# Kernel optimization log

Hardware: AMD Instinct MI355X
Metric: run time of the kernel (lower is better)

The kernel has to match this reference:

```python
import jax
import jax.numpy as jnp
from jax import lax
import numpy as np

D_MODEL = 1024
BATCH = 2
SEQ = 16384
DEPTH = 2

GRID_W = 64
CTX_LEN = 256

FNET_GROUPS = 4
FNET_GROUP_DIM = 128
FNET_WIDTH = FNET_GROUPS * FNET_GROUP_DIM

NA_HEADS = 8
NA_HEAD_DIM = 64
NA_WIDTH = NA_HEADS * NA_HEAD_DIM
NA_KH = 8
NA_KW = 16
NA_SCALE = NA_HEAD_DIM ** -0.5

MLA_HEADS = 8
MLA_Q_LORA = 256
MLA_KV_LORA = 128
MLA_NOPE_DIM = 64
MLA_ROPE_DIM = 32
MLA_V_DIM = 64
MLA_WIDTH = MLA_HEADS * MLA_V_DIM
MLA_SCALE = (MLA_NOPE_DIM + MLA_ROPE_DIM) ** -0.5
ATTN_BLOCK = 128
ROPE_BASE = 10000.0

N_BRANCH = 3
BRANCH_DIM = 512

FFN_HIDDEN = -(-8 * D_MODEL // (3 * 256)) * 256

NORM_EPS = 1e-5
DEEPNORM_ALPHA = (2 * DEPTH) ** 0.25
DEEPNORM_BETA = (8 * DEPTH) ** -0.25

IN_SIZES = (FNET_WIDTH, NA_WIDTH, NA_WIDTH, NA_WIDTH, MLA_Q_LORA, MLA_KV_LORA, MLA_ROPE_DIM, N_BRANCH * D_MODEL)
IN_DIM = int(sum(IN_SIZES))
IN_OFFSETS = [int(v) for v in np.cumsum(IN_SIZES)[:-1]]


def layer_norm(x, g, b):
    xf = x.astype(jnp.float32)
    mu = jnp.mean(xf, axis=-1, keepdims=True)
    var = jnp.mean(jnp.square(xf - mu), axis=-1, keepdims=True)
    y = (xf - mu) * lax.rsqrt(var + NORM_EPS) * g.astype(jnp.float32) + b.astype(jnp.float32)
    return y.astype(x.dtype)


def rms_norm(x, g):
    xf = x.astype(jnp.float32)
    y = xf * lax.rsqrt(jnp.mean(jnp.square(xf), axis=-1, keepdims=True) + NORM_EPS) * g.astype(jnp.float32)
    return y.astype(x.dtype)


def rope_tables(n):
    t = jnp.arange(n, dtype=jnp.int32)
    rows = (t // GRID_W).astype(jnp.float32)
    cols = (t % GRID_W).astype(jnp.float32)
    n_freq = MLA_ROPE_DIM // 4
    inv_freq = ROPE_BASE ** (-jnp.arange(n_freq, dtype=jnp.float32) / n_freq)
    ang = jnp.concatenate([rows[:, None] * inv_freq, cols[:, None] * inv_freq], axis=-1)
    return jnp.cos(ang), jnp.sin(ang)


def axial_rope(x, cos, sin):
    xf = x.astype(jnp.float32)
    half = x.shape[-1] // 2
    x1, x2 = xf[..., :half], xf[..., half:]
    return jnp.concatenate([x1 * cos - x2 * sin, x2 * cos + x1 * sin], axis=-1).astype(x.dtype)


def split_heads(z, n_heads):
    b, n, w = z.shape
    return z.reshape(b, n, n_heads, w // n_heads)


def fourier_mix(z):
    b, n, _ = z.shape
    zg = z.reshape(b, n, FNET_GROUPS, FNET_GROUP_DIM).astype(jnp.float32)
    y = jnp.fft.fft2(zg, axes=(1, 3), norm='ortho').real
    return y.reshape(b, n, FNET_WIDTH).astype(z.dtype)


def softmax_attend(q, k, v, scale):
    s = jnp.einsum('bqhd,bkhd->bhqk', q, k, preferred_element_type=jnp.float32) * scale
    p = jax.nn.softmax(s, axis=-1).astype(v.dtype)
    return jnp.einsum('bhqk,bkhd->bqhd', p, v)


def blocked_attend(q, k, v, scale):
    b, n, h, dq = q.shape
    qb = q.reshape(b, n // ATTN_BLOCK, ATTN_BLOCK, h, dq).transpose(1, 0, 2, 3, 4)
    out = lax.map(lambda qi: softmax_attend(qi, k, v, scale), qb)
    return out.transpose(1, 0, 2, 3, 4).reshape(b, n, h, v.shape[-1])


def neighbourhood_attention(q, k, v, k_ctx, v_ctx, rpb, n_rows):
    b, n, h, dh = q.shape
    kh = min(NA_KH, n_rows)
    kw = NA_KW
    qg = q.reshape(b, n_rows, GRID_W, h, dh).transpose(1, 0, 2, 3, 4)
    kg = k.reshape(b, n_rows, GRID_W, h, dh)
    vg = v.reshape(b, n_rows, GRID_W, h, dh)
    cols = jnp.arange(GRID_W, dtype=jnp.int32)
    col_start = jnp.clip(cols - kw // 2, 0, GRID_W - kw)
    col_idx = col_start[:, None] + jnp.arange(kw, dtype=jnp.int32)
    dc = col_idx - cols[:, None] + (NA_KW - 1)
    rpb_c = rpb.astype(jnp.float32)[:, :, dc]
    n_loc = kh * kw

    def row_fn(args):
        r, q_r = args
        rs = jnp.clip(r - kh // 2, 0, n_rows - kh)
        k_rows = lax.dynamic_slice_in_dim(kg, rs, kh, axis=1)
        v_rows = lax.dynamic_slice_in_dim(vg, rs, kh, axis=1)
        k_win = k_rows[:, :, col_idx]
        v_win = v_rows[:, :, col_idx]
        dr = rs + jnp.arange(kh, dtype=jnp.int32) - r + (NA_KH - 1)
        bias = jnp.take(rpb_c, dr, axis=1).transpose(0, 2, 1, 3)
        s_loc = jnp.einsum('bwhd,bkwjhd->bhwkj', q_r, k_win, preferred_element_type=jnp.float32) * NA_SCALE + bias[None]
        s_ctx = jnp.einsum('bwhd,bchd->bhwc', q_r, k_ctx, preferred_element_type=jnp.float32) * NA_SCALE
        s = jnp.concatenate([s_loc.reshape(b, h, GRID_W, n_loc), s_ctx], axis=-1)
        p = jax.nn.softmax(s, axis=-1).astype(v.dtype)
        p_loc = p[..., :n_loc].reshape(b, h, GRID_W, kh, kw)
        p_ctx = p[..., n_loc:]
        return (jnp.einsum('bhwkj,bkwjhd->bwhd', p_loc, v_win)
                + jnp.einsum('bhwc,bchd->bwhd', p_ctx, v_ctx))

    out = lax.map(row_fn, (jnp.arange(n_rows, dtype=jnp.int32), qg))
    return out.transpose(1, 0, 2, 3, 4).reshape(b, n, h * dh)


def mla_queries(cq, g_q, w_uq, w_qr, rope):
    b, n, _ = cq.shape
    cq = rms_norm(cq, g_q)
    q_nope = (cq @ w_uq).reshape(b, n, MLA_HEADS, MLA_NOPE_DIM)
    q_rope = (cq @ w_qr).reshape(b, n, MLA_HEADS, MLA_ROPE_DIM)
    if rope is not None:
        q_rope = axial_rope(q_rope, rope[0][:, None, :], rope[1][:, None, :])
    return jnp.concatenate([q_nope, q_rope], axis=-1)


def mla_keys_values(ckv, kr, g_kv, w_uk, w_uv, rope):
    b, n, _ = ckv.shape
    ckv = rms_norm(ckv, g_kv)
    k_nope = (ckv @ w_uk).reshape(b, n, MLA_HEADS, MLA_NOPE_DIM)
    v = (ckv @ w_uv).reshape(b, n, MLA_HEADS, MLA_V_DIM)
    if rope is not None:
        kr = axial_rope(kr, rope[0], rope[1])
    k_rope = jnp.broadcast_to(kr[:, :, None, :], (b, n, MLA_HEADS, MLA_ROPE_DIM))
    return jnp.concatenate([k_nope, k_rope], axis=-1), v


def merge_branches(ys, g, w_branch, w_out):
    b, n, _ = g.shape
    y = jnp.stack(ys, axis=2)
    proj = jnp.einsum('bngi,gio->bngo', y, w_branch)
    gate = jax.nn.sigmoid(g.reshape(b, n, N_BRANCH, D_MODEL).astype(jnp.float32)).astype(proj.dtype)
    return jnp.sum(gate * proj, axis=2) @ w_out


def mixer(h, hc, lp, rope, n_rows, need_ctx):
    b, n, _ = h.shape
    f, nq, nk, nv, cq, ckv, kr, g = jnp.split(h @ lp['w_in'], IN_OFFSETS, axis=-1)
    fc, nqc, nkc, nvc, cqc, ckvc, krc, gc = jnp.split(hc @ lp['w_in'], IN_OFFSETS, axis=-1)
    na_kc, na_vc = split_heads(nkc, NA_HEADS), split_heads(nvc, NA_HEADS)
    mla_kc, mla_vc = mla_keys_values(ckvc, krc, lp['g_kv'], lp['w_uk'], lp['w_uv'], None)
    y_f = fourier_mix(f)
    y_na = neighbourhood_attention(split_heads(nq, NA_HEADS), split_heads(nk, NA_HEADS), split_heads(nv, NA_HEADS),
                                   na_kc, na_vc, lp['rpb'], n_rows)
    mla_k, mla_v = mla_keys_values(ckv, kr, lp['g_kv'], lp['w_uk'], lp['w_uv'], rope)
    mla_q = mla_queries(cq, lp['g_q'], lp['w_uq'], lp['w_qr'], rope)
    y_mla = blocked_attend(mla_q, jnp.concatenate([mla_kc, mla_k], axis=1),
                           jnp.concatenate([mla_vc, mla_v], axis=1), MLA_SCALE).reshape(b, n, MLA_WIDTH)
    out = merge_branches([y_f, y_na, y_mla], g, lp['w_branch'], lp['w_out'])
    if not need_ctx:
        return out, None
    n_ctx = hc.shape[1]
    yc_f = fourier_mix(fc)
    yc_na = softmax_attend(split_heads(nqc, NA_HEADS), na_kc, na_vc, NA_SCALE).reshape(b, n_ctx, NA_WIDTH)
    mla_qc = mla_queries(cqc, lp['g_q'], lp['w_uq'], lp['w_qr'], None)
    yc_mla = softmax_attend(mla_qc, mla_kc, mla_vc, MLA_SCALE).reshape(b, n_ctx, MLA_WIDTH)
    out_c = merge_branches([yc_f, yc_na, yc_mla], gc, lp['w_branch'], lp['w_out'])
    return out, out_c


def swiglu(h, w_gate, w_up, w_down):
    return (jax.nn.silu(h @ w_gate) * (h @ w_up)) @ w_down


def setup_inputs(seed: int = 0) -> dict:
    key = jax.random.key(seed)
    ks = jax.random.split(key, 32)

    def nrm(k, shape, scale):
        return jax.random.normal(k, shape, dtype=jnp.float32) * scale

    L, D, F = DEPTH, D_MODEL, FFN_HIDDEN
    return {
        'x': nrm(ks[0], (BATCH, SEQ, D), 1.0),
        'c': nrm(ks[1], (BATCH, D), 1.0),
        'ctx': nrm(ks[2], (BATCH, CTX_LEN, D), 1.0),
        'c_ctx': nrm(ks[3], (D,), 1.0),
        'ln_in_g': 1.0 + nrm(ks[4], (D,), 0.02),
        'ln_in_b': nrm(ks[5], (D,), 0.02),
        'w_mod': nrm(ks[6], (L, D, 6 * D), 0.1 * D ** -0.5),
        'b_mod': nrm(ks[7], (L, 6 * D), 0.02),
        'w_in': nrm(ks[8], (L, D, IN_DIM), D ** -0.5),
        'mla_q_norm_g': 1.0 + nrm(ks[9], (L, MLA_Q_LORA), 0.02),
        'mla_kv_norm_g': 1.0 + nrm(ks[10], (L, MLA_KV_LORA), 0.02),
        'w_uq': nrm(ks[11], (L, MLA_Q_LORA, MLA_HEADS * MLA_NOPE_DIM), MLA_Q_LORA ** -0.5),
        'w_qr': nrm(ks[12], (L, MLA_Q_LORA, MLA_HEADS * MLA_ROPE_DIM), MLA_Q_LORA ** -0.5),
        'w_uk': nrm(ks[13], (L, MLA_KV_LORA, MLA_HEADS * MLA_NOPE_DIM), MLA_KV_LORA ** -0.5),
        'w_uv': nrm(ks[14], (L, MLA_KV_LORA, MLA_HEADS * MLA_V_DIM), MLA_KV_LORA ** -0.5),
        'na_rpb': nrm(ks[15], (L, NA_HEADS, 2 * NA_KH - 1, 2 * NA_KW - 1), 0.1),
        'w_branch': nrm(ks[16], (L, N_BRANCH, BRANCH_DIM, D), BRANCH_DIM ** -0.5),
        'w_out': nrm(ks[17], (L, D, D), DEEPNORM_BETA * D ** -0.5),
        'ln1_g': 1.0 + nrm(ks[18], (L, D), 0.02),
        'ln1_b': nrm(ks[19], (L, D), 0.02),
        'ln2_g': 1.0 + nrm(ks[20], (L, D), 0.02),
        'ln2_b': nrm(ks[21], (L, D), 0.02),
        'w_ffn_gate': nrm(ks[22], (L, D, F), D ** -0.5),
        'w_ffn_up': nrm(ks[23], (L, D, F), D ** -0.5),
        'w_ffn_down': nrm(ks[24], (L, F, D), DEEPNORM_BETA * F ** -0.5),
    }


def reference(x, c, ctx, c_ctx, ln_in_g, ln_in_b, w_mod, b_mod, w_in, mla_q_norm_g, mla_kv_norm_g,
              w_uq, w_qr, w_uk, w_uv, na_rpb, w_branch, w_out, ln1_g, ln1_b, ln2_g, ln2_b,
              w_ffn_gate, w_ffn_up, w_ffn_down):
    n = x.shape[1]
    n_rows = n // GRID_W
    rope = rope_tables(n)
    x_lat = layer_norm(x, ln_in_g, ln_in_b)
    x_ctx = layer_norm(ctx, ln_in_g, ln_in_b)
    silu_c = jax.nn.silu(c)
    silu_cc = jax.nn.silu(c_ctx)
    for l in range(DEPTH):
        last = l == DEPTH - 1
        lp = {'w_in': w_in[l], 'g_q': mla_q_norm_g[l], 'g_kv': mla_kv_norm_g[l], 'w_uq': w_uq[l],
# ... rest of the reference not shown
```

## Files before the change

### kernel.hip

```cpp
#include <hip/hip_runtime.h>
#include <hip/hip_cooperative_groups.h>
#include <stdint.h>
#include <cstdio>
namespace cg = cooperative_groups;

#ifndef COOP
#define COOP 1
#endif

typedef __attribute__((ext_vector_type(8))) short bf16x8;
typedef __attribute__((ext_vector_type(4))) short bf16x4;
typedef __attribute__((ext_vector_type(16))) float f32x16;
typedef unsigned short u16;
typedef __attribute__((ext_vector_type(4))) unsigned int u32x4;

constexpr int D = 1024;
constexpr int NBATCH = 2;
constexpr int SEQ = 16384;
constexpr int CTXL = 256;
constexpr int KPB = SEQ + CTXL;
constexpr int T = NBATCH * KPB;
constexpr int NRT = T / 128;
constexpr int FH = 2816;
constexpr int IN_DIM = 5536;
// ... 582 lines not shown
  const int nQ = NRT * 6, nKV = NRT * 8, nFA = 1024 * 2, nKR = NRT;
  const int total = nQ + nKV + nFA + nKR;
  for (int t = bid; t < total; t += nb) {
    if (t < nQ) {
      const int rt = t / 6, ct = t - rt * 6;
      const int row0 = rt * 128, b = row0 / KPB, kk0 = row0 - b * KPB;
      row_rms(LAT + (size_t)row0 * 512, 512, 256, rs);
      f32x16 acc[2][2];
      zero_acc(acc);
      gemm_core(acc, wsp<u16>(p, O_WUQ) + (size_t)ct * 128 * 256, 256, LAT + (size_t)row0 * 512, 512, 256, smem);
      u16* QM = wsp<u16>(p, O_QM);
      if (ct < 4) {
#pragma unroll
        for (int i = 0; i < 2; i++)
#pragma unroll
          for (int j = 0; j < 2; j++)
#pragma unroll
            for (int g = 0; g < 4; g++) {
              const int rl = wn_ * 64 + j * 32 + r_;
              const int col = ct * 128 + wm_ * 64 + i * 32 + 8 * g + 4 * hh_;
              const int h = col >> 6, d = col & 63;
              const float sc = rs[rl] * MLA_SCALE_L2;
              uint2 o;
              o.x = pack2(acc[i][j][4 * g] * sc, acc[i][j][4 * g + 1] * sc);
              o.y = pack2(acc[i][j][4 * g + 2] * sc, acc[i][j][4 * g + 3] * sc);
              *(uint2*)(QM + (size_t)(row0 + rl) * 768 + h * 96 + d) = o;
            }
      } else {
        const int wt = (ct - 4) * 2 + wm_;
#pragma unroll
        for (int j = 0; j < 2; j++) {
          const int rl = wn_ * 64 + j * 32 + r_;
          const float sc = rs[rl] * MLA_SCALE_L2;
#pragma unroll
          for (int g = 0; g < 4; g++) {
            const int idx = wt * 32 + 8 * g + 4 * hh_;
            const int h = idx >> 4, e16 = idx & 15;
            float o1[4], o2[4];
#pragma unroll
            for (int q = 0; q < 4; q++) {
              float cs, sn;
              rope_cs(kk0 + rl, e16 + q, cs, sn);
              const float x1 = acc[0][j][4 * g + q] * sc, x2 = acc[1][j][4 * g + q] * sc;
              o1[q] = x1 * cs - x2 * sn;
              o2[q] = x2 * cs + x1 * sn;
            }
            u16* qd = QM + (size_t)(row0 + rl) * 768 + h * 96 + 64 + e16;
            uint2 o;
            o.x = pack2(o1[0], o1[1]);
            o.y = pack2(o1[2], o1[3]);
            *(uint2*)qd = o;
            o.x = pack2(o2[0], o2[1]);
            o.y = pack2(o2[2], o2[3]);
            *(uint2*)(qd + 16) = o;
          }
        }
      }
      __syncthreads();
    } else if (t < nQ + nKV) {
      const int t2 = t - nQ;
      const int rt = t2 >> 3, ct = t2 & 7;
      const int row0 = rt * 128, b = row0 / KPB, kk0 = row0 - b * KPB;
      row_rms(LAT + (size_t)row0 * 512 + 256, 512, 128, rs);
      f32x16 acc[2][2];
      zero_acc(acc);
      if (ct < 4) {
        gemm_core(acc, wsp<u16>(p, O_WUKV) + (size_t)ct * 128 * 128, 128, LAT + (size_t)row0 * 512 + 256, 512, 128,
                  smem);
        u16* KN = wsp<u16>(p, O_KN);
#pragma unroll
        for (int i = 0; i < 2; i++)
#pragma unroll
          for (int j = 0; j < 2; j++)
#pragma unroll
            for (int g = 0; g < 4; g++) {
              const int rl = wn_ * 64 + j * 32 + r_;
              const int col = ct * 128 + wm_ * 64 + i * 32 + 8 * g + 4 * hh_;
              const float sc = rs[rl];
              uint2 o;
              o.x = pack2(acc[i][j][4 * g] * sc, acc[i][j][4 * g + 1] * sc);
              o.y = pack2(acc[i][j][4 * g + 2] * sc, acc[i][j][4 * g + 3] * sc);
              *(uint2*)(KN + (size_t)(row0 + rl) * 512 + col) = o;
            }
      } else {
        gemm_core(acc, LAT + (size_t)row0 * 512 + 256, 512, wsp<u16>(p, O_WUKV) + (size_t)ct * 128 * 128, 128, 128,
                  smem);
        u16* VMT = wsp<u16>(p, O_VMT);
#pragma unroll
        for (int i = 0; i < 2; i++)
#pragma unroll
          for (int j = 0; j < 2; j++)
#pragma unroll
            for (int g = 0; g < 4; g++) {
              const int rl = wm_ * 64 + i * 32 + 8 * g + 4 * hh_;
              const int col = (ct - 4) * 128 + wn_ * 64 + j * 32 + r_;
              uint2 o;
              o.x = pack2(acc[i][j][4 * g] * rs[rl], acc[i][j][4 * g + 1] * rs[rl + 1]);
              o.y = pack2(acc[i][j][4 * g + 2] * rs[rl + 2], acc[i][j][4 * g + 3] * rs[rl + 3]);
              *(uint2*)(VMT + ((size_t)(b * 512 + col)) * KPB + kk0 + rl) = o;
            }
      }
      __syncthreads();
    } else if (t < nQ + nKV + nFA) {
      const int t2 = t - nQ - nKV;
      const int rt = t2 >> 1, ct = t2 & 1;
      const int b = rt >> 9, jj = rt & 511;
      f32x16 acc[2][2];
      zero_acc(acc);
      gemm_core(acc, wsp<u16>(p, O_D1) + (size_t)rt * 128 * 256, 256, wsp<u16>(p, O_MA) + (size_t)ct * 128 * 256, 256,
                256, smem);
      const float* TW = wsp<float>(p, O_TW);
      u16* D2 = wsp<u16>(p, O_D2);
      const int klo = ct * 64 + wn_ * 32 + r_;
#pragma unroll
      for (int i = 0; i < 2; i++)
#pragma unroll
        for (int g = 0; g < 4; g++) {
          const int nlo = wm_ * 64 + i * 32 + 8 * g + 4 * hh_;
          float re[4], im[4];
#pragma unroll
          for (int q = 0; q < 4; q++) {
            const float2 tw = *(const float2*)(TW + ((size_t)klo * 128 + nlo + q) * 2);
            const float ar = acc[i][0][4 * g + q], ai = acc[i][1][4 * g + q];
            re[q] = ar * tw.x + ai * tw.y;
            im[q] = ai * tw.x - ar * tw.y;
          }
          u16* d = D2 + ((((size_t)(b * 128 + klo)) * 512 + jj) * 2) * 128 + nlo;
          uint2 o;
          o.x = pack2(re[0], re[1]);
          o.y = pack2(re[2], re[3]);
          *(uint2*)d = o;
          o.x = pack2(im[0], im[1]);
          o.y = pack2(im[2], im[3]);
          *(uint2*)(d + 128) = o;
        }
    } else {
      const int rt = t - nQ - nKV - nFA;
      u16* KRR = wsp<u16>(p, O_KRR);
      for (int idx = ltid(); idx < 128 * 16; idx += 256) {
        const int rl = idx >> 4, e16 = idx & 15;
        const int row = rt * 128 + rl, b = row / KPB, kk = row - b * KPB;
        const float x1 = bf2f(LAT[(size_t)row * 512 + 384 + e16]), x2 = bf2f(LAT[(size_t)row * 512 + 400 + e16]);
        float cs, sn;
        rope_cs(kk, e16, cs, sn);
        KRR[(size_t)row * 32 + e16] = f2bf(x1 * cs - x2 * sn);
        KRR[(size_t)row * 32 + 16 + e16] = f2bf(x2 * cs + x1 * sn);
      }
    }
  }
}

template <int MODE>
__device__ void attn_item(const Params& p, int l, int b, int h, int q0  ,
                          int ntiles, int rs0, int ycol, u16* smem) {
  constexpr int DQK = MODE == 0 ? 96 : 64;
  constexpr int KSTR = DQK + 8;
  constexpr int NKS = DQK / 16;
  constexpr int CPR = DQK / 8;
  constexpr int NKC = 64 * CPR / 256;
  const int tid = ltid(), lane = tid & 63, wave = tid >> 6, r = lane & 31, hh = lane >> 5;
  u16* Ks = smem;
  u16* Vs = smem + 2 * 64 * KSTR;
  const u16* Kg = MODE == 0 ? wsp<u16>(p, O_KN) : wsp<u16>(p, O_KNA);
  const u16* Kr = wsp<u16>(p, O_KRR);
  const u16* Vg = (MODE == 0 ? wsp<u16>(p, O_VMT) : wsp<u16>(p, O_VNAT)) + (size_t)(b * 512 + h * 64) * KPB;
  const int qk = q0 + wave * 32 + r;
  const size_t qrow = (size_t)b * KPB + qk;
  bf16x8 qf[NKS];
  {
    const u16* qp = MODE == 0 ? wsp<u16>(p, O_QM) + qrow * 768 + h * 96 : wsp<u16>(p, O_QNA) + qrow * 512 + h * 64;
#pragma unroll
    for (int ks = 0; ks < NKS; ks++) qf[ks] = *(const bf16x8*)(qp + ks * 16 + hh * 8);
  }
  int qr = 0, qc = 0, rsq = 0, cs = 0;
  const float* rpb = nullptr;
  if (MODE == 1 && rs0 >= 0) {
    const int tkn = qk - CTXL;
    qr = tkn >> 6;
    qc = tkn & 63;
    rsq = min(max(qr - 4, 0), 248);
    cs = min(max(qc - 8, 0), 48);
    rpb = p.rpb + ((size_t)(l * 8 + h)) * 15 * 31;
  }
  f32x16 o[2], ol;
#pragma unroll
  for (int e = 0; e < 16; e++) { o[0][e] = 0.f; o[1][e] = 0.f; ol[e] = 0.f; }
  float m = -1e30f;
  const bf16x8 ones = {(short)0x3F80, (short)0x3F80, (short)0x3F80, (short)0x3F80,
                       (short)0x3F80, (short)0x3F80, (short)0x3F80, (short)0x3F80};

  u32x4 kr0A, kr1A, kr2A, vr0A, vr1A, kr0B, kr1B, kr2B, vr0B, vr1B;
  kr2A = kr1A = kr0A = vr0A = vr1A = kr2B = kr1B = kr0B = vr0B = vr1B = (u32x4){0u, 0u, 0u, 0u};
#define TILE_KK0(t) ((MODE == 1 && (t) >= 4) ? (CTXL + 64 * min(rs0 + (t)-4, 255)) : 64 * (t))
#define LOAD_K1(i, dstv)                                                             \
  {                                                                                  \
    const int c = tid + 256 * (i);                                                   \
    const int row = c / CPR, cc = c - row * CPR;                                     \
    const size_t grow = (size_t)b * KPB + kk0_ + row;                                \
    const u16* src_ = (MODE == 0 && cc >= 8) ? (Kr + grow * 32 + (cc - 8) * 8) : (Kg + grow * 512 + h * 64 + cc * 8); \
    dstv = *(const u32x4*)src_;                                                      \
  }
#define LOAD_V1(i, dstv)                                                             \
  {                                                                                  \
    const int c = tid + 256 * (i);                                                   \
    const int d = c >> 3, cc = c & 7;                                                \
    dstv = *(const u32x4*)(Vg + (size_t)d * KPB + kk0_ + cc * 8);                    \
  }
#define LOAD_K(t, S)                                                                 \
  {                                                                                  \
    const int kk0_ = TILE_KK0(t);                                                    \
    LOAD_K1(0, kr0##S) LOAD_K1(1, kr1##S) if (NKC == 3) LOAD_K1(2, kr2##S)            \
  }
#define LOAD_V(t, S)                                                                 \
  {                                                                                  \
    const int kk0_ = TILE_KK0(t);                                                    \
    LOAD_V1(0, vr0##S) LOAD_V1(1, vr1##S)                                            \
  }
#define STORE_K1(buf, i, srcv)                                                       \
  {                                                                                  \
    const int c = tid + 256 * (i);                                                   \
    const int row = c / CPR, cc = c - row * CPR;                                     \
    *(u32x4*)(Ks + (buf)*64 * KSTR + row * KSTR + cc * 8) = srcv;                    \
  }
#define STORE_V1(buf, i, srcv)                                                       \
  {                                                                                  \
    const int c = tid + 256 * (i);                                                   \
    const int d = c >> 3, cc = c & 7;                                                \
    u32x4 sv_ = srcv;                                                                \
    if (d & 8) sv_ = (u32x4){sv_[2], sv_[3], sv_[0], sv_[1]};                        \
    *(u32x4*)(Vs + (buf)*64 * 72 + d * 72 + cc * 8) = sv_;                           \
  }
#define STORE_K(buf, S) { STORE_K1(buf, 0, kr0##S) STORE_K1(buf, 1, kr1##S) if (NKC == 3) STORE_K1(buf, 2, kr2##S) }
#define STORE_V(buf, S) { STORE_V1(buf, 0, vr0##S) STORE_V1(buf, 1, vr1##S) }
#define QK_TILE(sdst, kbuf, t)                                                                     \
  {                                                                                                \
    _Pragma("unroll") for (int e = 0; e < 16; e++) { sdst[0][e] = 0.f; sdst[1][e] = 0.f; }         \
    const u16* kb_ = Ks + (kbuf)*64 * KSTR + r * KSTR + hh * 8;                                    \
    _Pragma("unroll") for (int ks = 0; ks < NKS; ks++) {                                           \
      const bf16x8 kf0 = *(const bf16x8*)(kb_ + ks * 16);                                          \
      const bf16x8 kf1 = *(const bf16x8*)(kb_ + 32 * KSTR + ks * 16);                              \
      sdst[0] = __builtin_amdgcn_mfma_f32_32x32x16_bf16(kf0, qf[ks], sdst[0], 0, 0, 0);            \
      sdst[1] = __builtin_amdgcn_mfma_f32_32x32x16_bf16(kf1, qf[ks], sdst[1], 0, 0, 0);            \
    }                                                                                              \
    if (MODE == 1 && (t) >= 4) {                                                                   \
      const int kr_ = rs0 + (t)-4;                                                                 \
      const bool rowok = (kr_ >= rsq) && (kr_ < rsq + 8);                                          \
      const float* rp = rpb + (kr_ - qr + 7) * 31 + (15 - qc);                                     \
      _Pragma("unroll") for (int kb = 0; kb < 2; kb++) _Pragma("unroll") for (int e = 0; e < 16; e++) { \
        const int kc = kb * 32 + (e & 3) + 8 * (e >> 2) + 4 * hh;                                  \
        const bool valid = rowok && (kc >= cs) && (kc < cs + 16);                                  \
        float bias = 0.f;                                                                          \
        if (valid) bias = rp[kc];                                                                  \
        sdst[kb][e] = valid ? sdst[kb][e] + bias * LOG2E : -1e30f;                                 \
      }                                                                                            \
    }                                                                                              \
  }
#define SOFTMAX_PV(vbuf)                                                                           \
  {                                                                                                \
    float tmax = sc[0][0];                                                                         \
    _Pragma("unroll") for (int e = 1; e < 16; e++) tmax = fmaxf(tmax, sc[0][e]);                   \
    _Pragma("unroll") for (int e = 0; e < 16; e++) tmax = fmaxf(tmax, sc[1][e]);                   \
    {                                                                                              \
      const uint32_t tu = __float_as_uint(tmax);                                                   \
      const auto sw = __builtin_amdgcn_permlane32_swap(tu, tu, false, false);                      \
      tmax = fmaxf(__uint_as_float(sw[0]), __uint_as_float(sw[1]));                                \
    }                                                                                              \
             \
    if (__any(tmax > m + 8.f)) {                                                                   \
      const float mnew = fmaxf(m, tmax);                                                           \
      const float alpha = __builtin_amdgcn_exp2f(m - mnew);                                        \
      m = mnew;                                                                                    \
      _Pragma("unroll") for (int e = 0; e < 16; e++) { o[0][e] *= alpha; o[1][e] *= alpha; ol[e] *= alpha; } \
    }                                                                                              \
    const u16* vb_ = Vs + (vbuf)*64 * 72 + r * 72 + vsw;                                           \
    _Pragma("unroll") for (int kb = 0; kb < 2; kb++) _Pragma("unroll") for (int st = 0; st < 2; st++) { \
      u32x4 pu;                                                                                    \
      _Pragma("unroll") for (int q = 0; q < 4; q++)                                                \
        pu[q] = pack2(__builtin_amdgcn_exp2f(sc[kb][8 * st + 2 * q] - m),                          \
                      __builtin_amdgcn_exp2f(sc[kb][8 * st + 2 * q + 1] - m));                     \
      const bf16x8 pbv = __builtin_bit_cast(bf16x8, pu);                                           \
      _Pragma("unroll") for (int db = 0; db < 2; db++) {                                           \
        const u16* vp = vb_ + db * 32 * 72 + kb * 32 + 16 * st;                                    \
        const bf16x4 vlo = *(const bf16x4*)(vp);                                                   \
        const bf16x4 vhi = *(const bf16x4*)(vp + 8);                                               \
        const bf16x8 vfv = __builtin_shufflevector(vlo, vhi, 0, 1, 2, 3, 4, 5, 6, 7);              \
        o[db] = __builtin_amdgcn_mfma_f32_32x32x16_bf16(vfv, pbv, o[db], 0, 0, 0);                 \
      }                                                                                            \
      ol = __builtin_amdgcn_mfma_f32_32x32x16_bf16(ones, pbv, ol, 0, 0, 0);                        \
    }                                                                                              \
  }
#define ATT_STEP(t, LD, ST)                                        \
  {                                                                \
    const int cur = (t)&1;                                         \
    LOAD_K(min((t) + 3, tl), LD)                                   \
    LOAD_V(min((t) + 2, tl), LD)                                   \
    __builtin_amdgcn_sched_barrier(0);                             \
    if ((t) + 1 < ntiles) QK_TILE(sn, cur ^ 1, (t) + 1)            \
    SOFTMAX_PV(cur)                                                \
    STORE_K(cur, ST)                                               \
    STORE_V(cur ^ 1, ST)                                           \
    __syncthreads();                                               \
    sc[0] = sn[0];                                                 \
    sc[1] = sn[1];                                                 \
  }

  const int tl = ntiles - 1;
  LOAD_K(0, A)
  LOAD_V(0, A)
  STORE_K(0, A)
  STORE_V(0, A)
  LOAD_K(min(1, tl), A)
  STORE_K(1, A)
  LOAD_K(min(2, tl), A)
  LOAD_V(min(1, tl), A)
  __syncthreads();
  f32x16 sc[2], sn[2];
  QK_TILE(sc, 0, 0)
#pragma unroll
  for (int e = 0; e < 16; e++) { sn[0][e] = 0.f; sn[1][e] = 0.f; }
  const int vsw = 4 * (hh ^ ((r >> 3) & 1));
  __syncthreads();
  for (int t = 0; t < ntiles; t += 2) {
    ATT_STEP(t, B, A)
    ATT_STEP(t + 1, A, B)
  }
  const float inv = 1.f / ol[0];
  u16* yp = wsp<u16>(p, O_Y) + qrow * 1536 + ycol + h * 64;
#pragma unroll
  for (int db = 0; db < 2; db++)
#pragma unroll
    for (int g = 0; g < 4; g++) {
      uint2 ov;
      ov.x = pack2(o[db][4 * g] * inv, o[db][4 * g + 1] * inv);
      ov.y = pack2(o[db][4 * g + 2] * inv, o[db][4 * g + 3] * inv);
      *(uint2*)(yp + db * 32 + 8 * g + 4 * hh) = ov;
    }
#undef TILE_KK0
#undef LOAD_K1
#undef LOAD_V1
#undef LOAD_K
#undef LOAD_V
#undef STORE_K1
#undef STORE_V1
#undef STORE_K
#undef STORE_V
#undef QK_TILE
#undef SOFTMAX_PV
#undef ATT_STEP
}

__device__ void phase_p3(const Params& p, int l, bool last, int bid, int nb, u16* smem) {
  EPI_DECL
  const int nMLA = 2048, nNA = 2048, nFB = 1024;
  const int nC = last ? 0 : (32 + 32 + 16);
  const int total = nMLA + nNA + nFB + nC;
  for (int t = bid; t < total; t += nb) {
    int kind, b = 0, h = 0, q0 = 0, ntl = 0, rs0 = -1;
    size_t aoff = 0, boff = 0;
    int Kf = 256, j0 = 0, tok0 = 0, tokmul = 1, colbase = 0;
    if (t < nMLA) {
      kind = 0;
      h = t & 7;
      const int rest = t >> 3;
      b = rest >> 7;
      q0 = CTXL + (rest & 127) * 128;
      ntl = 260;
    } else if (t < nMLA + nNA) {
      kind = 1;
      const int t2 = t - nMLA;
      h = t2 & 7;
      const int rest = t2 >> 3, rp = rest & 127;
      b = rest >> 7;
      rs0 = min(max(2 * rp - 4, 0), 248);
      const int rs1 = min(max(2 * rp + 1 - 4, 0), 248);
      q0 = CTXL + rp * 128;
      ntl = (4 + (rs1 + 8 - rs0) + 1) & ~1;
    } else if (t < nMLA + nNA + nFB) {
      kind = 2;
      const int rt = t - nMLA - nNA;
      const int bk = rt >> 2;
      j0 = (rt & 3) * 128;
      b = bk >> 7;
      tok0 = CTXL + (bk & 127);
      tokmul = 128;
      aoff = O_D2 + (size_t)rt * 128 * 256 * 2;
      boff = O_MB;
      Kf = 256;
    } else {
      const int t2 = t - nMLA - nNA - nFB;
      if (t2 < 64) {
        kind = t2 >> 5;
        const int t3 = t2 & 31;
        h = t3 & 7;
        b = (t3 >> 3) & 1;
        q0 = (t3 >> 4) * 128;
        ntl = 4;
      } else {
        kind = 2;
        const int t3 = t2 - 64;
        const int rt = t3 >> 1, ct = t3 & 1;
        b = rt >> 2;
        j0 = (rt & 3) * 128;
        colbase = ct * 128;
        aoff = O_D1C + (size_t)rt * 128 * 512 * 2;
        boff = O_MC + (size_t)ct * 128 * 512 * 2;
        Kf = 512;
      }
    }
    if (kind == 0) {
      attn_item<0>(p, l, b, h, q0, ntl, -1, 1024, smem);
    } else if (kind == 1) {
      attn_item<1>(p, l, b, h, q0, ntl, rs0, 512, smem);
    } else {
      f32x16 acc[2][2];
      zero_acc(acc);
      gemm_core(acc, wsp<u16>(p, aoff), Kf, wsp<u16>(p, boff), Kf, Kf, smem);
      u16* Y = wsp<u16>(p, O_Y);
#pragma unroll
      for (int i = 0; i < 2; i++)
#pragma unroll
        for (int j = 0; j < 2; j++)
#pragma unroll
          for (int g = 0; g < 4; g++) {
            const int jj = j0 + wm_ * 64 + i * 32 + 8 * g + 4 * hh_;
            const int tok = tok0 + (colbase + wn_ * 64 + j * 32 + r_) * tokmul;
            uint2 ov;
            ov.x = pack2(acc[i][j][4 * g], acc[i][j][4 * g + 1]);
            ov.y = pack2(acc[i][j][4 * g + 2], acc[i][j][4 * g + 3]);
            *(uint2*)(Y + ((size_t)b * KPB + tok) * 1536 + jj) = ov;
          }
    }
  }
}

__device__ __forceinline__ int n_row_tiles(bool last) { return last ? NRT - 4 : NRT; }
__device__ __forceinline__ int row_tile(bool last, int i) {
  if (!last) return i;
  return i < 128 ? i + 2 : i + 4;
}

__device__ void phase_p4(const Params& p, int l, bool last, int bid, int nb, u16* smem) {
  EPI_DECL
  const u16* A = wsp<u16>(p, O_A);
  const u16* Y = wsp<u16>(p, O_Y);
  u16* M = wsp<u16>(p, O_M);
  uint4* stash = wsp<uint4>(p, O_QM) + (size_t)bid * 24 * 256 + ltid();
  const int nrt_ = n_row_tiles(last);
  PATCH_LOOP_BEGIN(nrt_, 8, 8, 8)
    const int rt = row_tile(last, prt), ct = pct;
#pragma unroll 1
    for (int g = 0; g < 3; g++) {
      f32x16 acc[2][2];
      zero_acc(acc);
      gemm_core<true>(acc, wsp<u16>(p, O_WG) + (size_t)(g * 1024 + ct * 128) * D, D, A + (size_t)rt * 128 * D, D, D,
                      smem);
#pragma unroll
      for (int i = 0; i < 2; i++)
#pragma unroll
        for (int j = 0; j < 2; j++)
#pragma unroll
          for (int e = 0; e < 2; e++) {
            uint4 gq4;
            gq4.x = pack2(fsigmoid(acc[i][j][8 * e]), fsigmoid(acc[i][j][8 * e + 1]));
            gq4.y = pack2(fsigmoid(acc[i][j][8 * e + 2]), fsigmoid(acc[i][j][8 * e + 3]));
            gq4.z = pack2(fsigmoid(acc[i][j][8 * e + 4]), fsigmoid(acc[i][j][8 * e + 5]));
            gq4.w = pack2(fsigmoid(acc[i][j][8 * e + 6]), fsigmoid(acc[i][j][8 * e + 7]));
            stash[(g * 8 + (i * 2 + j) * 2 + e) * 256] = gq4;
          }
    }
    f32x16 mg[2][2];
    zero_acc(mg);
#pragma unroll 1
    for (int g = 0; g < 3; g++) {
      f32x16 acc[2][2];
      zero_acc(acc);
      gemm_core<false>(acc, wsp<u16>(p, O_WB) + (size_t)(g * 1024 + ct * 128) * 512, 512,
                       Y + (size_t)rt * 128 * 1536 + g * 512, 1536, 512, smem);
#pragma unroll
      for (int i = 0; i < 2; i++)
#pragma unroll
        for (int j = 0; j < 2; j++)
#pragma unroll
          for (int e = 0; e < 2; e++) {
            const uint4 gq4 = stash[(g * 8 + (i * 2 + j) * 2 + e) * 256];
            const uint32_t gw[4] = {gq4.x, gq4.y, gq4.z, gq4.w};
#pragma unroll
            for (int q = 0; q < 4; q++) {
              mg[i][j][8 * e + 2 * q] += __uint_as_float(gw[q] << 16) * acc[i][j][8 * e + 2 * q];
              mg[i][j][8 * e + 2 * q + 1] += __uint_as_float(gw[q] & 0xffff0000u) * acc[i][j][8 * e + 2 * q + 1];
            }
          }
    }
#pragma unroll
    for (int i = 0; i < 2; i++)
#pragma unroll
      for (int j = 0; j < 2; j++)
#pragma unroll
        for (int g = 0; g < 4; g++) {
          const int row = rt * 128 + wn_ * 64 + j * 32 + r_;
          const int col = ct * 128 + wm_ * 64 + i * 32 + 8 * g + 4 * hh_;
          uint2 o;
// ... 227 lines not shown
```

Baseline: 9.532 ms.

## Fold softmax max subtraction into QK MFMA and defer rescaling in attention

The attention inner loop now seeds the QK accumulator with -m through an extra rank-1 MFMA (a one-hot K against a bf16 -m vector). This removes the per-element max subtraction before exp2. The running-max update moves after the PV step and fires only when a tile exceeds the bf16-quantised reference by more than 8. Global K/V addresses are precomputed once as 32-bit byte offsets, and K and V for the same tile are loaded together two tiles ahead. In exchange, the QK of the next tile no longer overlaps the current softmax, and unnormalised probabilities of up to about 2^8 are packed to bf16.

```diff
diff --git a/kernel.hip b/kernel.hip
--- a/kernel.hip
+++ b/kernel.hip
@@ -758,7 +758,7 @@
 
 template <int MODE>
 __device__ void attn_item(const Params& p, int l, int b, int h, int q0  ,
-                          int ntiles, int rs0, int ycol, u16* smem) {
+                          int ntiles  , int rs0, int ycol, u16* smem) {
   constexpr int DQK = MODE == 0 ? 96 : 64;
   constexpr int KSTR = DQK + 8;
   constexpr int NKS = DQK / 16;
@@ -767,9 +767,7 @@
   const int tid = ltid(), lane = tid & 63, wave = tid >> 6, r = lane & 31, hh = lane >> 5;
   u16* Ks = smem;
   u16* Vs = smem + 2 * 64 * KSTR;
-  const u16* Kg = MODE == 0 ? wsp<u16>(p, O_KN) : wsp<u16>(p, O_KNA);
-  const u16* Kr = wsp<u16>(p, O_KRR);
-  const u16* Vg = (MODE == 0 ? wsp<u16>(p, O_VMT) : wsp<u16>(p, O_VNAT)) + (size_t)(b * 512 + h * 64) * KPB;
+  const unsigned char* wsb = p.ws;
   const int qk = q0 + wave * 32 + r;
   const size_t qrow = (size_t)b * KPB + qk;
   bf16x8 qf[NKS];
@@ -778,6 +776,9 @@
 #pragma unroll
     for (int ks = 0; ks < NKS; ks++) qf[ks] = *(const bf16x8*)(qp + ks * 16 + hh * 8);
   }
+  const short one_or_zero = hh == 0 ? (short)0x3F80 : (short)0;
+  const bf16x8 kone = {one_or_zero, 0, 0, 0, 0, 0, 0, 0};
+  bf16x8 qm = {0, 0, 0, 0, 0, 0, 0, 0};
   int qr = 0, qc = 0, rsq = 0, cs = 0;
   const float* rpb = nullptr;
   if (MODE == 1 && rs0 >= 0) {
@@ -791,62 +792,77 @@
   f32x16 o[2], ol;
 #pragma unroll
   for (int e = 0; e < 16; e++) { o[0][e] = 0.f; o[1][e] = 0.f; ol[e] = 0.f; }
-  float m = -1e30f;
+  float m = 0.f;
   const bf16x8 ones = {(short)0x3F80, (short)0x3F80, (short)0x3F80, (short)0x3F80,
                        (short)0x3F80, (short)0x3F80, (short)0x3F80, (short)0x3F80};
 
+#define KGEO(i)                                                                                          \
+  uint32_t kof##i, kmu##i;                                                                               \
+  int kls##i;                                                                                            \
+  {                                                                                                      \
+    const int c = tid + 256 * (i);                                                                       \
+    const int row = c / CPR, cc = c - row * CPR;                                                         \
+    if (MODE == 0 && cc >= 8) {                                                                          \
+      kof##i = (uint32_t)(O_KRR + ((size_t)(b * KPB + row) * 32 + (cc - 8) * 8) * 2);                    \
+      kmu##i = 64u;                                                                                      \
+    } else {                                                                                             \
+      kof##i = (uint32_t)((MODE == 0 ? O_KN : O_KNA) + ((size_t)(b * KPB + row) * 512 + h * 64 + cc * 8) * 2); \
+      kmu##i = 1024u;                                                                                    \
+    }                                                                                                    \
+    kls##i = row * KSTR + cc * 8;                                                                        \
+  }
+#define VGEO(i)                                                                                          \
+  uint32_t vof##i;                                                                                       \
+  int vls##i;                                                                                            \
+  bool vsx##i;                                                                                           \
+  {                                                                                                      \
+    const int c = tid + 256 * (i);                                                                       \
+    const int d = c >> 3, cc = c & 7;                                                                    \
+    vof##i = (uint32_t)((MODE == 0 ? O_VMT : O_VNAT) + ((size_t)(b * 512 + h * 64 + d) * KPB + cc * 8) * 2); \
+    vls##i = d * 72 + cc * 8;                                                                            \
+    vsx##i = (d & 8) != 0;                                                                               \
+  }
+  KGEO(0) KGEO(1) KGEO(2) VGEO(0) VGEO(1)
+  (void)kof2; (void)kmu2; (void)kls2;
   u32x4 kr0A, kr1A, kr2A, vr0A, vr1A, kr0B, kr1B, kr2B, vr0B, vr1B;
   kr2A = kr1A = kr0A = vr0A = vr1A = kr2B = kr1B = kr0B = vr0B = vr1B = (u32x4){0u, 0u, 0u, 0u};
-#define TILE_KK0(t) ((MODE == 1 && (t) >= 4) ? (CTXL + 64 * min(rs0 + (t)-4, 255)) : 64 * (t))
-#define LOAD_K1(i, dstv)                                                             \
-  {                                                                                  \
-    const int c = tid + 256 * (i);                                                   \
-    const int row = c / CPR, cc = c - row * CPR;                                     \
-    const size_t grow = (size_t)b * KPB + kk0_ + row;                                \
-    const u16* src_ = (MODE == 0 && cc >= 8) ? (Kr + grow * 32 + (cc - 8) * 8) : (Kg + grow * 512 + h * 64 + cc * 8); \
-    dstv = *(const u32x4*)src_;                                                      \
-  }
-#define LOAD_V1(i, dstv)                                                             \
-  {                                                                                  \
-    const int c = tid + 256 * (i);                                                   \
-    const int d = c >> 3, cc = c & 7;                                                \
-    dstv = *(const u32x4*)(Vg + (size_t)d * KPB + kk0_ + cc * 8);                    \
-  }
-#define LOAD_K(t, S)                                                                 \
-  {                                                                                  \
-    const int kk0_ = TILE_KK0(t);                                                    \
-    LOAD_K1(0, kr0##S) LOAD_K1(1, kr1##S) if (NKC == 3) LOAD_K1(2, kr2##S)            \
-  }
-#define LOAD_V(t, S)                                                                 \
-  {                                                                                  \
-    const int kk0_ = TILE_KK0(t);                                                    \
-    LOAD_V1(0, vr0##S) LOAD_V1(1, vr1##S)                                            \
-  }
-#define STORE_K1(buf, i, srcv)                                                       \
-  {                                                                                  \
-    const int c = tid + 256 * (i);                                                   \
-    const int row = c / CPR, cc = c - row * CPR;                                     \
-    *(u32x4*)(Ks + (buf)*64 * KSTR + row * KSTR + cc * 8) = srcv;                    \
-  }
-#define STORE_V1(buf, i, srcv)                                                       \
-  {                                                                                  \
-    const int c = tid + 256 * (i);                                                   \
-    const int d = c >> 3, cc = c & 7;                                                \
-    u32x4 sv_ = srcv;                                                                \
-    if (d & 8) sv_ = (u32x4){sv_[2], sv_[3], sv_[0], sv_[1]};                        \
-    *(u32x4*)(Vs + (buf)*64 * 72 + d * 72 + cc * 8) = sv_;                           \
-  }
-#define STORE_K(buf, S) { STORE_K1(buf, 0, kr0##S) STORE_K1(buf, 1, kr1##S) if (NKC == 3) STORE_K1(buf, 2, kr2##S) }
-#define STORE_V(buf, S) { STORE_V1(buf, 0, vr0##S) STORE_V1(buf, 1, vr1##S) }
-#define QK_TILE(sdst, kbuf, t)                                                                     \
+#define TILE_KK0(t) ((MODE == 1 && (t) >= 4) ? (uint32_t)(CTXL + 64 * min(rs0 + (t)-4, 255)) : (uint32_t)(64 * (t)))
+#define LOAD_KV(t, S)                                                                   \
+  {                                                                                     \
+    const uint32_t kk0_ = TILE_KK0(t);                                                  \
+    kr0##S = *(const u32x4*)(wsb + (size_t)(kof0 + kk0_ * kmu0));                       \
+    kr1##S = *(const u32x4*)(wsb + (size_t)(kof1 + kk0_ * kmu1));                       \
+    if (NKC == 3) kr2##S = *(const u32x4*)(wsb + (size_t)(kof2 + kk0_ * kmu2));         \
+    vr0##S = *(const u32x4*)(wsb + (size_t)(vof0 + kk0_ * 2u));                         \
+    vr1##S = *(const u32x4*)(wsb + (size_t)(vof1 + kk0_ * 2u));                         \
+  }
+#define STORE_V1(buf, i, srcv)                                                          \
+  {                                                                                     \
+    u32x4 sv_ = srcv;                                                                   \
+    if (vsx##i) sv_ = (u32x4){sv_[2], sv_[3], sv_[0], sv_[1]};                          \
+    *(u32x4*)(Vs + (buf)*64 * 72 + vls##i) = sv_;                                       \
+  }
+#define STORE_KV(buf, S)                                                                \
+  {                                                                                     \
+    *(u32x4*)(Ks + (buf)*64 * KSTR + kls0) = kr0##S;                                    \
+    *(u32x4*)(Ks + (buf)*64 * KSTR + kls1) = kr1##S;                                    \
+    if (NKC == 3) *(u32x4*)(Ks + (buf)*64 * KSTR + kls2) = kr2##S;                      \
+    STORE_V1(buf, 0, vr0##S) STORE_V1(buf, 1, vr1##S)                                   \
+  }
+#define QK_TILE(kbuf, t)                                                                           \
   {                                                                                                \
-    _Pragma("unroll") for (int e = 0; e < 16; e++) { sdst[0][e] = 0.f; sdst[1][e] = 0.f; }         \
     const u16* kb_ = Ks + (kbuf)*64 * KSTR + r * KSTR + hh * 8;                                    \
+    {                                                                                              \
+      f32x16 z_;                                                                                   \
+      _Pragma("unroll") for (int e = 0; e < 16; e++) z_[e] = 0.f;                                  \
+      sc[0] = __builtin_amdgcn_mfma_f32_32x32x16_bf16(kone, qm, z_, 0, 0, 0);                      \
+      sc[1] = sc[0];                                                                               \
+    }                                                                                              \
     _Pragma("unroll") for (int ks = 0; ks < NKS; ks++) {                                           \
       const bf16x8 kf0 = *(const bf16x8*)(kb_ + ks * 16);                                          \
       const bf16x8 kf1 = *(const bf16x8*)(kb_ + 32 * KSTR + ks * 16);                              \
-      sdst[0] = __builtin_amdgcn_mfma_f32_32x32x16_bf16(kf0, qf[ks], sdst[0], 0, 0, 0);            \
-      sdst[1] = __builtin_amdgcn_mfma_f32_32x32x16_bf16(kf1, qf[ks], sdst[1], 0, 0, 0);            \
+      sc[0] = __builtin_amdgcn_mfma_f32_32x32x16_bf16(kf0, qf[ks], sc[0], 0, 0, 0);                \
+      sc[1] = __builtin_amdgcn_mfma_f32_32x32x16_bf16(kf1, qf[ks], sc[1], 0, 0, 0);                \
     }                                                                                              \
     if (MODE == 1 && (t) >= 4) {                                                                   \
       const int kr_ = rs0 + (t)-4;                                                                 \
@@ -857,33 +873,39 @@
         const bool valid = rowok && (kc >= cs) && (kc < cs + 16);                                  \
         float bias = 0.f;                                                                          \
         if (valid) bias = rp[kc];                                                                  \
-        sdst[kb][e] = valid ? sdst[kb][e] + bias * LOG2E : -1e30f;                                 \
+        sc[kb][e] = valid ? sc[kb][e] + bias * LOG2E : -1e30f;                                     \
       }                                                                                            \
     }                                                                                              \
   }
+#define TILE_MAX(tmax)                                                                             \
+  {                                                                                                \
+    tmax = sc[0][0];                                                                               \
+    _Pragma("unroll") for (int e = 1; e < 16; e++) tmax = fmaxf(tmax, sc[0][e]);                   \
+    _Pragma("unroll") for (int e = 0; e < 16; e++) tmax = fmaxf(tmax, sc[1][e]);                   \
+    const uint32_t tu = __float_as_uint(tmax);                                                     \
+    const auto sw = __builtin_amdgcn_permlane32_swap(tu, tu, false, false);                        \
+    tmax = fmaxf(__uint_as_float(sw[0]), __uint_as_float(sw[1]));                                  \
+  }
+#define MOVE_REF(mnew_)                                                                            \
+  {                                                                                                \
+    const float mq_ = bf2f(f2bf(mnew_));                                                           \
+    const float delta_ = mq_ - m;                                                                  \
+    const float alpha = __builtin_amdgcn_exp2f(-delta_);                                           \
+    m = mq_;                                                                                       \
+    _Pragma("unroll") for (int e = 0; e < 16; e++) {                                               \
+      o[0][e] *= alpha; o[1][e] *= alpha; ol[e] *= alpha;                                          \
+      sc[0][e] -= delta_; sc[1][e] -= delta_;                                                      \
+    }                                                                                              \
+    qm[0] = (hh == 0) ? (short)f2bf(-m) : (short)0;                                                \
+  }
 #define SOFTMAX_PV(vbuf)                                                                           \
   {                                                                                                \
-    float tmax = sc[0][0];                                                                         \
-    _Pragma("unroll") for (int e = 1; e < 16; e++) tmax = fmaxf(tmax, sc[0][e]);                   \
-    _Pragma("unroll") for (int e = 0; e < 16; e++) tmax = fmaxf(tmax, sc[1][e]);                   \
-    {                                                                                              \
-      const uint32_t tu = __float_as_uint(tmax);                                                   \
-      const auto sw = __builtin_amdgcn_permlane32_swap(tu, tu, false, false);                      \
-      tmax = fmaxf(__uint_as_float(sw[0]), __uint_as_float(sw[1]));                                \
-    }                                                                                              \
-             \
-    if (__any(tmax > m + 8.f)) {                                                                   \
-      const float mnew = fmaxf(m, tmax);                                                           \
-      const float alpha = __builtin_amdgcn_exp2f(m - mnew);                                        \
-      m = mnew;                                                                                    \
-      _Pragma("unroll") for (int e = 0; e < 16; e++) { o[0][e] *= alpha; o[1][e] *= alpha; ol[e] *= alpha; } \
-    }                                                                                              \
     const u16* vb_ = Vs + (vbuf)*64 * 72 + r * 72 + vsw;                                           \
     _Pragma("unroll") for (int kb = 0; kb < 2; kb++) _Pragma("unroll") for (int st = 0; st < 2; st++) { \
       u32x4 pu;                                                                                    \
       _Pragma("unroll") for (int q = 0; q < 4; q++)                                                \
-        pu[q] = pack2(__builtin_amdgcn_exp2f(sc[kb][8 * st + 2 * q] - m),                          \
-                      __builtin_amdgcn_exp2f(sc[kb][8 * st + 2 * q + 1] - m));                     \
+        pu[q] = pack2(__builtin_amdgcn_exp2f(sc[kb][8 * st + 2 * q]),                              \
+                      __builtin_amdgcn_exp2f(sc[kb][8 * st + 2 * q + 1]));                         \
       const bf16x8 pbv = __builtin_bit_cast(bf16x8, pu);                                           \
       _Pragma("unroll") for (int db = 0; db < 2; db++) {                                           \
         const u16* vp = vb_ + db * 32 * 72 + kb * 32 + 16 * st;                                    \
@@ -895,41 +917,51 @@
       ol = __builtin_amdgcn_mfma_f32_32x32x16_bf16(ones, pbv, ol, 0, 0, 0);                        \
     }                                                                                              \
   }
+#define DEFER_REF(tmax)                                                                            \
+  if (__any(tmax > 8.f)) {                                                                         \
+    const float mq_ = bf2f(f2bf(m + fmaxf(tmax, 0.f)));                                            \
+    const float alpha = __builtin_amdgcn_exp2f(m - mq_);                                           \
+    m = mq_;                                                                                       \
+    _Pragma("unroll") for (int e = 0; e < 16; e++) { o[0][e] *= alpha; o[1][e] *= alpha; ol[e] *= alpha; } \
+    qm[0] = (hh == 0) ? (short)f2bf(-m) : (short)0;                                                \
+  }
 #define ATT_STEP(t, LD, ST)                                        \
   {                                                                \
     const int cur = (t)&1;                                         \
-    LOAD_K(min((t) + 3, tl), LD)                                   \
-    LOAD_V(min((t) + 2, tl), LD)                                   \
+    LOAD_KV(min((t) + 2, tl), LD)                                  \
     __builtin_amdgcn_sched_barrier(0);                             \
-    if ((t) + 1 < ntiles) QK_TILE(sn, cur ^ 1, (t) + 1)            \
+    QK_TILE(cur, t)                                                \
     SOFTMAX_PV(cur)                                                \
-    STORE_K(cur, ST)                                               \
-    STORE_V(cur ^ 1, ST)                                           \
+    float tmax;                                                    \
+    TILE_MAX(tmax)                                                 \
+    DEFER_REF(tmax)                                                \
+    STORE_KV(cur ^ 1, ST)                                          \
     __syncthreads();                                               \
-    sc[0] = sn[0];                                                 \
-    sc[1] = sn[1];                                                 \
   }
 
   const int tl = ntiles - 1;
-  LOAD_K(0, A)
-  LOAD_V(0, A)
-  STORE_K(0, A)
-  STORE_V(0, A)
-  LOAD_K(min(1, tl), A)
-  STORE_K(1, A)
-  LOAD_K(min(2, tl), A)
-  LOAD_V(min(1, tl), A)
+  const int vsw = 4 * (hh ^ ((r >> 3) & 1));
+  f32x16 sc[2];
+  LOAD_KV(0, A)
+  STORE_KV(0, A)
+  LOAD_KV(min(1, tl), A)
   __syncthreads();
-  f32x16 sc[2], sn[2];
-  QK_TILE(sc, 0, 0)
-#pragma unroll
-  for (int e = 0; e < 16; e++) { sn[0][e] = 0.f; sn[1][e] = 0.f; }
-  const int vsw = 4 * (hh ^ ((r >> 3) & 1));
-  __syncthreads();
-  for (int t = 0; t < ntiles; t += 2) {
-    ATT_STEP(t, B, A)
-    ATT_STEP(t + 1, A, B)
-  }
+  {
+    LOAD_KV(min(2, tl), B)
+    __builtin_amdgcn_sched_barrier(0);
+    QK_TILE(0, 0)
+    float tmax;
+    TILE_MAX(tmax)
+    MOVE_REF(tmax)
+    SOFTMAX_PV(0)
+    STORE_KV(1, A)
+    __syncthreads();
+  }
+  for (int t = 1; t + 1 < ntiles; t += 2) {
+    ATT_STEP(t, A, B)
+    ATT_STEP(t + 1, B, A)
+  }
+  ATT_STEP(tl, A, B)
   const float inv = 1.f / ol[0];
   u16* yp = wsp<u16>(p, O_Y) + qrow * 1536 + ycol + h * 64;
 #pragma unroll
@@ -941,18 +973,18 @@
       ov.y = pack2(o[db][4 * g + 2] * inv, o[db][4 * g + 3] * inv);
       *(uint2*)(yp + db * 32 + 8 * g + 4 * hh) = ov;
     }
+#undef KGEO
+#undef VGEO
 #undef TILE_KK0
-#undef LOAD_K1
-#undef LOAD_V1
-#undef LOAD_K
-#undef LOAD_V
-#undef STORE_K1
+#undef LOAD_KV
 #undef STORE_V1
-#undef STORE_K
-#undef STORE_V
+#undef STORE_KV
 #undef QK_TILE
+#undef TILE_MAX
+#undef MOVE_REF
 #undef SOFTMAX_PV
 #undef ATT_STEP
+#undef DEFER_REF
 }
 
 __device__ void phase_p3(const Params& p, int l, bool last, int bid, int nb, u16* smem) {
```

Result: faster. 9.128 ms (-4.2%).
